# Optimization experiments

Hardware: AMD Instinct MI355X
Metric: run time of the kernel (lower is better)

The kernel has to match this reference:

```python
import jax
import jax.numpy as jnp
from jax import lax

D_MODEL = 4096
BATCH = 2
SEQ = 8192
DEPTH = 2

MEM_LEN = 256
N_MIXERS = 2
N_POOL_LAYERS = (DEPTH + N_MIXERS - 1) // N_MIXERS
N_NSA_LAYERS = DEPTH // N_MIXERS

POOL_WINDOWS = (2, 4, 8, 16)
POOL_GROUPS = len(POOL_WINDOWS)
POOL_GC = D_MODEL // POOL_GROUPS

HEAD_DIM = 128
NSA_HEADS = D_MODEL // HEAD_DIM
NSA_KV_GROUPS = 4
NSA_HPG = NSA_HEADS // NSA_KV_GROUPS
NSA_BRANCHES = 3
CMP_LEN = 32
CMP_STRIDE = 16
CMP_HIDDEN = 512
SEL_BLOCK = 64
N_SELECT = 16
WINDOW = 512
NSA_Q_BLOCK = 64
Q_WIDTH = NSA_HEADS * HEAD_DIM
KV_WIDTH = NSA_BRANCHES * 2 * NSA_KV_GROUPS * HEAD_DIM
GATE_WIDTH = NSA_BRANCHES * NSA_HEADS
NSA_IN_WIDTH = Q_WIDTH + KV_WIDTH + GATE_WIDTH
FORCED_SCORE = 1e6

XA_HEADS = 4
XA_WIDTH = XA_HEADS * HEAD_DIM

D_FF = 11008
CONV_WIDTH = 3

RMS_EPS = 1e-6
NEG_BIG = -1e30


def rmsnorm(x, g):
    xf = x.astype(jnp.float32)
    y = xf * lax.rsqrt(jnp.mean(xf * xf, axis=-1, keepdims=True) + RMS_EPS)
    return (y * g.astype(jnp.float32)).astype(x.dtype)


def alibi_slopes(n):
    return 2.0 ** (-8.0 * jnp.arange(1, n + 1, dtype=jnp.float32) / n)


def masked_softmax(s, mask):
    s = jnp.where(mask, s, NEG_BIG)
    m = jnp.max(s, axis=-1, keepdims=True)
    e = jnp.exp(s - m) * mask
    return e / jnp.maximum(jnp.sum(e, axis=-1, keepdims=True), 1e-30)


def pool_mixer(h, w, scale):
    B, S, D = h.shape
    hf = h.astype(jnp.float32)
    csum = jnp.cumsum(hf, axis=1)
    t1 = jnp.arange(1, S + 1, dtype=jnp.float32)
    parts = []
    for g, win in enumerate(POOL_WINDOWS):
        c = csum[..., g * POOL_GC:(g + 1) * POOL_GC]
        c_prev = jnp.pad(c, ((0, 0), (win, 0), (0, 0)))[:, :S]
        cnt = jnp.minimum(t1, float(win))
        parts.append((c - c_prev) / cnt[None, :, None])
    pooled = jnp.concatenate(parts, axis=-1)
    d = (pooled - hf).astype(h.dtype).reshape(B, S, POOL_GROUPS, POOL_GC)
    y = jnp.einsum('bsgc,gcd->bsgd', d, w).reshape(B, S, D)
    return y * scale


def compress_blocks(raw, pos, w1, b1, w2):
    B, S, G, dh = raw.shape
    ratio = CMP_LEN // CMP_STRIDE
    nch = S // CMP_STRIDE
    nc = nch - ratio + 1
    chunks = raw.reshape(B, nch, CMP_STRIDE, G, dh)
    blocks = jnp.concatenate([chunks[:, r:r + nc] for r in range(ratio)], axis=2)
    blocks = blocks + pos[None, None, :, None, :]
    flat = blocks.transpose(0, 1, 3, 2, 4).reshape(B, nc, G, CMP_LEN * dh)
    hid = jax.nn.gelu(flat @ w1 + b1)
    return hid @ w2


def nsa_mixer(h, w_in, w_out, cmp_pos, cmp_w1, cmp_b1, cmp_w2):
    B, S, _ = h.shape
    G, J, dh = NSA_KV_GROUPS, NSA_HPG, HEAD_DIM
    proj = h @ w_in
    q = proj[..., :Q_WIDTH].reshape(B, S, G, J, dh)
    kv = proj[..., Q_WIDTH:Q_WIDTH + KV_WIDTH].reshape(B, S, NSA_BRANCHES, 2, G, dh)
    gates = jax.nn.sigmoid(proj[..., Q_WIDTH + KV_WIDTH:].astype(jnp.float32)).reshape(B, S, NSA_BRANCHES, G, J)

    k_cmp = compress_blocks(kv[:, :, 0, 0], cmp_pos[0], cmp_w1[0], cmp_b1[0], cmp_w2[0])
    v_cmp = compress_blocks(kv[:, :, 0, 1], cmp_pos[1], cmp_w1[1], cmp_b1[1], cmp_w2[1])
    nc = k_cmp.shape[1]
    ns = S // SEL_BLOCK
    n_top = min(N_SELECT, ns)
    k_sel = kv[:, :, 1, 0].reshape(B, ns, SEL_BLOCK, G, dh).transpose(0, 3, 1, 2, 4)
    v_sel = kv[:, :, 1, 1].reshape(B, ns, SEL_BLOCK, G, dh).transpose(0, 3, 1, 2, 4)
    k_win = jnp.pad(kv[:, :, 2, 0], ((0, 0), (WINDOW, 0), (0, 0), (0, 0)))
    v_win = jnp.pad(kv[:, :, 2, 1], ((0, 0), (WINDOW, 0), (0, 0), (0, 0)))

    slope_b = alibi_slopes(NSA_HEADS).reshape(G, J)[None, :, :, None, None]
    scale = HEAD_DIM ** -0.5
    cmp_start = jnp.arange(nc) * CMP_STRIDE
    cmp_end = (cmp_start + CMP_LEN - 1).astype(jnp.float32)
    sel_start = jnp.arange(ns) * SEL_BLOCK
    overlap = ((cmp_start[:, None] < sel_start[None, :] + SEL_BLOCK)
               & (cmp_start[:, None] + CMP_LEN > sel_start[None, :])).astype(jnp.float32)
    blk_ids = jnp.arange(ns)
    bi = jnp.arange(B)[:, None, None, None]
    gi = jnp.arange(G)[None, :, None, None]
    sel_off = jnp.arange(SEL_BLOCK)
    win_off = jnp.arange(WINDOW + NSA_Q_BLOCK)
    QB = NSA_Q_BLOCK

    def block(qb):
        start = qb * QB
        t = start + jnp.arange(QB)
        tf = t.astype(jnp.float32)
        q_blk = lax.dynamic_slice_in_dim(q, start, QB, axis=1)
        g_blk = lax.dynamic_slice_in_dim(gates, start, QB, axis=1)
        d_c = tf[:, None] - cmp_end[None, :]
        s_c = jnp.einsum('bqgjd,bcgd->bgjqc', q_blk, k_cmp).astype(jnp.float32) * scale - slope_b * d_c
        p_c = masked_softmax(s_c, d_c >= 0)
        o_c = jnp.einsum('bgjqc,bcgd->bqgjd', p_c.astype(v_cmp.dtype), v_cmp)
        score = jnp.einsum('bgqc,cn->bgqn', jnp.sum(p_c, axis=2), overlap)
        cur = t // SEL_BLOCK
        forced = (blk_ids[None, :] == 0) | (blk_ids[None, :] == cur[:, None]) | (blk_ids[None, :] == cur[:, None] - 1)
        future = blk_ids[None, :] > cur[:, None]
        score = jnp.where(future, -1.0, jnp.where(forced, FORCED_SCORE, score))
        _, idx = lax.top_k(score, n_top)
        kg = k_sel[bi, gi, idx].reshape(B, G, QB, n_top * SEL_BLOCK, dh)
        vg = v_sel[bi, gi, idx].reshape(B, G, QB, n_top * SEL_BLOCK, dh)
        pos = (idx[..., None] * SEL_BLOCK + sel_off).reshape(B, G, QB, n_top * SEL_BLOCK)
        d_s = (t[None, None, :, None] - pos).astype(jnp.float32)[:, :, None]
        s_s = jnp.einsum('bqgjd,bgqkd->bgjqk', q_blk, kg).astype(jnp.float32) * scale - slope_b * d_s
        p_s = masked_softmax(s_s, d_s >= 0)
        o_s = jnp.einsum('bgjqk,bgqkd->bqgjd', p_s.astype(vg.dtype), vg)
        kw = lax.dynamic_slice_in_dim(k_win, start, WINDOW + QB, axis=1)
        vw = lax.dynamic_slice_in_dim(v_win, start, WINDOW + QB, axis=1)
        pos_w = start - WINDOW + win_off
        d_w = t[:, None] - pos_w[None, :]
        mask_w = (d_w >= 0) & (d_w < WINDOW) & (pos_w[None, :] >= 0)
        s_w = jnp.einsum('bqgjd,bkgd->bgjqk', q_blk, kw).astype(jnp.float32) * scale - slope_b * d_w.astype(jnp.float32)
        p_w = masked_softmax(s_w, mask_w)
        o_w = jnp.einsum('bgjqk,bkgd->bqgjd', p_w.astype(vw.dtype), vw)
        g = g_blk[..., None]
        o = g[:, :, 0] * o_c + g[:, :, 1] * o_s + g[:, :, 2] * o_w
        return o.astype(h.dtype)

    o = lax.map(block, jnp.arange(S // QB))
    o = o.transpose(1, 0, 2, 3, 4, 5).reshape(B, S, Q_WIDTH)
    return o @ w_out


def mem_cross_attn(h, memn, wq, wkv, wo):
    B, S, _ = h.shape
    M = memn.shape[1]
    q = (h @ wq).reshape(B, S, XA_HEADS, HEAD_DIM)
    kv = (memn @ wkv).reshape(B, M, 2, XA_HEADS, HEAD_DIM)
    k, v = kv[:, :, 0], kv[:, :, 1]
    s = jnp.einsum('bshd,bmhd->bhsm', q, k).astype(jnp.float32) * (HEAD_DIM ** -0.5)
    p = jax.nn.softmax(s, axis=-1)
    o = jnp.einsum('bhsm,bmhd->bshd', p.astype(v.dtype), v).reshape(B, S, XA_WIDTH)
    return o @ wo


def conv_ffn(h, w_gu, conv_w, conv_b, w_down):
    gu = h @ w_gu
    gate, up = gu[..., :D_FF], gu[..., D_FF:]
    gp = jnp.pad(gate, ((0, 0), (CONV_WIDTH - 1, 0), (0, 0)))
    gate = conv_w[0] * gp[:, :-2] + conv_w[1] * gp[:, 1:-1] + conv_w[2] * gp[:, 2:] + conv_b
    return (jax.nn.silu(gate) * up) @ w_down


def setup_inputs(seed: int = 0) -> dict:
    key = jax.random.key(seed)
    ks = jax.random.split(key, 24)
    f32 = jnp.float32

    def nrm(k, shape, s):
        return jax.random.normal(k, shape, f32) * s

    return {
        "x": nrm(ks[0], (BATCH, SEQ, D_MODEL), 1.0),
        "mem": nrm(ks[1], (BATCH, MEM_LEN, D_MODEL), 1.0),
        "ln_mix": 1.0 + nrm(ks[2], (DEPTH, 2, D_MODEL), 0.05),
        "ln_xa": 1.0 + nrm(ks[3], (DEPTH, 2, D_MODEL), 0.05),
        "ln_ffn": 1.0 + nrm(ks[4], (DEPTH, 2, D_MODEL), 0.05),
        "mem_norm": 1.0 + nrm(ks[5], (D_MODEL,), 0.05),
        "pool_w": nrm(ks[6], (N_POOL_LAYERS, POOL_GROUPS, POOL_GC, POOL_GC), POOL_GC ** -0.5),
        "pool_scale": 1.0 + nrm(ks[7], (N_POOL_LAYERS, D_MODEL), 0.1),
        "nsa_w_in": nrm(ks[8], (N_NSA_LAYERS, D_MODEL, NSA_IN_WIDTH), D_MODEL ** -0.5),
        "nsa_w_out": nrm(ks[9], (N_NSA_LAYERS, Q_WIDTH, D_MODEL), Q_WIDTH ** -0.5),
        "nsa_cmp_pos": nrm(ks[10], (N_NSA_LAYERS, 2, CMP_LEN, HEAD_DIM), 0.5),
        "nsa_cmp_w1": nrm(ks[11], (N_NSA_LAYERS, 2, CMP_LEN * HEAD_DIM, CMP_HIDDEN), (CMP_LEN * HEAD_DIM) ** -0.5),
        "nsa_cmp_b1": nrm(ks[12], (N_NSA_LAYERS, 2, CMP_HIDDEN), 0.01),
        "nsa_cmp_w2": nrm(ks[13], (N_NSA_LAYERS, 2, CMP_HIDDEN, HEAD_DIM), CMP_HIDDEN ** -0.5),
        "xa_wq": nrm(ks[14], (DEPTH, D_MODEL, XA_WIDTH), D_MODEL ** -0.5),
        "xa_wkv": nrm(ks[15], (DEPTH, D_MODEL, 2 * XA_WIDTH), D_MODEL ** -0.5),
        "xa_wo": nrm(ks[16], (DEPTH, XA_WIDTH, D_MODEL), XA_WIDTH ** -0.5),
        "ffn_w_gu": nrm(ks[17], (DEPTH, D_MODEL, 2 * D_FF), D_MODEL ** -0.5),
        "ffn_conv_w": nrm(ks[18], (DEPTH, CONV_WIDTH, D_FF), CONV_WIDTH ** -0.5),
        "ffn_conv_b": nrm(ks[19], (DEPTH, D_FF), 0.01),
        "ffn_w_down": nrm(ks[20], (DEPTH, D_FF, D_MODEL), D_FF ** -0.5),
    }


def reference(x, mem, ln_mix, ln_xa, ln_ffn, mem_norm, pool_w, pool_scale, nsa_w_in, nsa_w_out,
              nsa_cmp_pos, nsa_cmp_w1, nsa_cmp_b1, nsa_cmp_w2, xa_wq, xa_wkv, xa_wo,
              ffn_w_gu, ffn_conv_w, ffn_conv_b, ffn_w_down):
    memn = rmsnorm(mem, mem_norm)
    h = x
    for i in range(DEPTH):
        j = i // N_MIXERS
        a = rmsnorm(h, ln_mix[i, 0])
        if i % N_MIXERS == 0:
            a = pool_mixer(a, pool_w[j], pool_scale[j])
        else:
            a = nsa_mixer(a, nsa_w_in[j], nsa_w_out[j], nsa_cmp_pos[j], nsa_cmp_w1[j],
                          nsa_cmp_b1[j], nsa_cmp_w2[j])
        h = h + rmsnorm(a, ln_mix[i, 1])
        c = mem_cross_attn(rmsnorm(h, ln_xa[i, 0]), memn, xa_wq[i], xa_wkv[i], xa_wo[i])
        h = h + rmsnorm(c, ln_xa[i, 1])
        f = conv_ffn(rmsnorm(h, ln_ffn[i, 0]), ffn_w_gu[i], ffn_conv_w[i], ffn_conv_b[i], ffn_w_down[i])
        h = h + rmsnorm(f, ln_ffn[i, 1])
    return h
```

## Files before the change

### kernel.hip

```cpp
#include <hip/hip_runtime.h>
#include <cstdio>
#include <cstdint>

#ifndef MK_N_LAUNCHES
#define MK_N_LAUNCHES 1
#endif

#define GAS __attribute__((address_space(1)))
#define LAS __attribute__((address_space(3)))
typedef unsigned short bf16_t;
typedef short bf16x8 __attribute__((ext_vector_type(8)));
typedef short s16x4 __attribute__((ext_vector_type(4)));
typedef float f32x4 __attribute__((ext_vector_type(4)));
typedef float f32x2 __attribute__((ext_vector_type(2)));
typedef float f32x16 __attribute__((ext_vector_type(16)));
typedef unsigned u32x4 __attribute__((ext_vector_type(4)));
typedef unsigned u32x2 __attribute__((ext_vector_type(2)));

constexpr int NWAVES = 8, NTHR = 512;
constexpr int BATCH = 2, SEQ = 8192, DM = 4096, MTOK = BATCH * SEQ;
constexpr int MEMLEN = 256, MMEM = BATCH * MEMLEN;
constexpr int PGC = 1024;
constexpr int HD = 128, NSA_G = 4, NSA_J = 8;
constexpr int QW = 4096, KVW = 3072, GW_ = 96, NSA_INW = QW + KVW + GW_;
// ... 14 lines not shown
constexpr size_t WS_CMPW2 = 107 * MiB;
constexpr size_t WS_XAQ = 108 * MiB;
constexpr size_t WS_XAKV = 116 * MiB;
constexpr size_t WS_XAO = 132 * MiB;
constexpr size_t WS_WGU = 140 * MiB;
constexpr size_t WS_WDN = 484 * MiB;
constexpr size_t WS_HN = 656 * MiB;
constexpr size_t WS_Y = 784 * MiB;
constexpr size_t WS_SSP = 912 * MiB;
constexpr size_t WS_XR = 916 * MiB;
constexpr size_t WS_CMPB = 916 * MiB + 512 * 1024;
constexpr size_t WS_MEMN = 917 * MiB;
constexpr size_t WS_KVMEM = 921 * MiB;
constexpr size_t WS_QX = 923 * MiB;
constexpr size_t WS_OX = 939 * MiB;
constexpr size_t WS_GU = 955 * MiB;
constexpr size_t WS_ACT = 1643 * MiB;
constexpr size_t WS_NQ = 1987 * MiB;
constexpr size_t WS_NKV = 2115 * MiB;
constexpr size_t WS_GATES = 2212 * MiB;
constexpr size_t WS_HID = 2218 * MiB;
constexpr size_t WS_KVC = 2226 * MiB;
constexpr size_t WS_NO = 2228 * MiB;
constexpr size_t WS_END = 2356 * MiB;
constexpr int CW_BAR = 4096;

constexpr int RING_BYTES = 131072;
constexpr int LDSCTL_OFF = RING_BYTES, MISC_OFF = LDSCTL_OFF + 320;
constexpr int LDS_BYTES = 147456;

#define LDS_WAIT() asm volatile("s_waitcnt lgkmcnt(0)" ::: "memory")
#define VM_WAIT() asm volatile("s_waitcnt vmcnt(0)" ::: "memory")
__device__ __forceinline__ unsigned cvtpk(float lo, float hi) { unsigned r; asm volatile("v_cvt_pk_bf16_f32 %0, %1, %2" : "=v"(r) : "v"(lo), "v"(hi)); return r; }
__device__ __forceinline__ float bflo(unsigned w) { return __uint_as_float(w << 16); }
__device__ __forceinline__ float bfhi(unsigned w) { return __uint_as_float(w & 0xffff0000u); }
__device__ __forceinline__ int otid() { int t; asm volatile("v_mov_b32 %0, %1" : "=v"(t) : "v"((int)threadIdx.x)); return t; }
__device__ __forceinline__ float wave_sum(float v) {
#pragma unroll
    for (int o = 1; o < 64; o <<= 1) v += __shfl_xor(v, o);
    return v;
}
#define DPPF(v, ctrl) __int_as_float(__builtin_amdgcn_update_dpp(__float_as_int(v), __float_as_int(v), (ctrl), 0xF, 0xF, false))
__device__ __forceinline__ float wave_max(float v) {
    v = fmaxf(v, DPPF(v, 0xB1)); v = fmaxf(v, DPPF(v, 0x4E)); v = fmaxf(v, DPPF(v, 0x141)); v = fmaxf(v, DPPF(v, 0x140));
    v = fmaxf(v, DPPF(v, 0x142)); v = fmaxf(v, DPPF(v, 0x143));
    return __int_as_float(__builtin_amdgcn_readlane(__float_as_int(v), 63));
}
// ... 411 lines not shown
}

__device__ __forceinline__ void phase_cmp2(Frame& F) {
    const int tid = otid(), lane = tid & 63, wave = __builtin_amdgcn_readfirstlane(tid >> 6);
    const int gw = F.bid * NWAVES + wave, NGW = F.G * NWAVES;
    const bf16_t* HID = (const bf16_t*)(F.ws + WS_HID); const bf16_t* W2 = (const bf16_t*)(F.ws + WS_CMPW2); bf16_t* KVC = (bf16_t*)(F.ws + WS_KVC);
    for (int r = gw; r < 2 * 4096; r += NGW) { const int kv = r >> 12;
        const bf16_t* h = HID + (size_t)r * CMP_HID; const bf16_t* wa = W2 + ((size_t)kv * HD + 2 * lane) * CMP_HID; const bf16_t* wb = wa + CMP_HID;
        float s0 = 0.f, s1 = 0.f;
#pragma unroll 4
        for (int k = 0; k < CMP_HID; k += 8) { float hf[8], a[8], b[8]; unpack8(*(const u32x4*)(h + k), hf); unpack8(*(const u32x4*)(wa + k), a); unpack8(*(const u32x4*)(wb + k), b);
#pragma unroll
            for (int j = 0; j < 8; ++j) { s0 += hf[j] * a[j]; s1 += hf[j] * b[j]; } }
        if ((r & 511) == 511) { s0 = 0.f; s1 = 0.f; }
        *(unsigned*)(KVC + (size_t)r * HD + 2 * lane) = cvtpk(s0, s1);
    }
}


namespace att {
constexpr int SHM = 16384;
constexpr int V_OFF = 0, K_OFF = 2 * SHM;
constexpr int SG_OFF = 65536, SL_OFF = SG_OFF + 16384, SELW_OFF = SL_OFF + 16384, TL_OFF = SELW_OFF + 512;
#define KSWZ(row, colB) ((row) * 256 + ((colB) ^ (((row) & 7) << 4)))
#define SBAR() __builtin_amdgcn_sched_barrier(0)
__device__ __forceinline__ int v_st(int k, int c) { const int kk = (k & ~0xC) | ((k & 4) << 1) | ((k & 8) >> 1); return ((kk >> 3) * 4 + (c >> 5)) * 512 + ((kk & 7) * 32 + (c & 31)) * 2; }
__device__ __forceinline__ int v_rd_base(int lane) { return ((lane & 3) << 3) | (((lane >> 2) & 3) << 6) | (((lane >> 4) & 1) << 5) | (((lane >> 5) & 1) << 8); }
constexpr int v_rd_off(int d0, int ks, int half) { return d0 * 512 + ks * 4096 + half * 2048; }
__device__ __forceinline__ int crow(int r, int hi) { return (r & 3) + 8 * (r >> 2) + 4 * hi; }

__device__ __forceinline__ void qkt(f32x16& p0, f32x16& p1, const LAS unsigned char* lds  , int r32, int hi, const bf16x8 (&qr)[8]) {
#pragma unroll
    for (int r = 0; r < 16; ++r) { p0[r] = 0.f; p1[r] = 0.f; }
    const LAS unsigned char* kb[4];
#pragma unroll
    for (int dd = 0; dd < 4; ++dd) kb[dd] = lds + KSWZ(r32, (dd * 16 + hi * 8) * 2);
#pragma unroll
    for (int d0 = 0; d0 < 8; ++d0) { const LAS unsigned char* a = kb[d0 & 3] + (d0 >> 2) * 128;
        const bf16x8 b0 = *(const LAS bf16x8*)a;
        const bf16x8 b1 = *(const LAS bf16x8*)(a + 32 * 256);
        p0 = __builtin_amdgcn_mfma_f32_32x32x16_bf16(b0, qr[d0], p0, 0, 0, 0);
        p1 = __builtin_amdgcn_mfma_f32_32x32x16_bf16(b1, qr[d0], p1, 0, 0, 0); }
}
__device__ __forceinline__ void pv_tile(f32x16 (&o)[4], int vb0  , bf16x8 pa0, bf16x8 pa1, bf16x8 pa2, bf16x8 pa3) {
#define TRRD(dst, off) asm volatile("ds_read_b64_tr_b16 %0, %1 offset:%2" : "=&v"(dst) : "v"(vb0), "i"(off) : "memory")
#define PV_D0(d0) do { s16x4 l0, l1, l2, l3, h0, h1, h2, h3; constexpr int b_ = v_rd_off(d0, 0, 0); \
// ... 75 lines not shown
                } \
                bf16x8 pa0, pa1, pa2, pa3; \
                PK4(e0, 0, pa0); PK4(e0, 8, pa1); PK4(e1, 0, pa2); PK4(e1, 8, pa3); \
                SBAR(); pv_tile(o, vb0 + (BUF) * SHM, pa0, pa1, pa2, pa3); \
            } \
        } \
        if (more_) { VM_WAIT(); A_WRITE((BUF) ^ 1); } \
        __syncthreads(); } while (0)
#define PK4(P, B_, OUT) do { unsigned a0 = cvtpk(P[B_ + 0], P[B_ + 1]), a1 = cvtpk(P[B_ + 2], P[B_ + 3]); \
        unsigned b0 = cvtpk(P[B_ + 4], P[B_ + 5]), b1 = cvtpk(P[B_ + 6], P[B_ + 7]); \
        auto r0 = __builtin_amdgcn_permlane32_swap(a0, b0, false, false); auto r1 = __builtin_amdgcn_permlane32_swap(a1, b1, false, false); \
        u32x4 w = {r0[0], r1[0], r0[1], r1[1]}; OUT = *reinterpret_cast<bf16x8*>(&w); } while (0)
    if (NT <= 0) return;
    { const int k0 = KEY0(0); A_LOAD(k0); VM_WAIT(); A_WRITE(0); }
    __syncthreads();
#pragma unroll 1
    for (int i = 0; i < NT; ++i) { const int buf = i & 1; A_STEP(i, buf); }
#undef PK4
#undef A_STEP
#undef A_WRITE
#undef A_LOAD
#undef KEY0
}
#define ATT_STORE_O(ROWPTR_EXPR) do { \
    _Pragma("unroll") for (int r = 0; r < 16; ++r) { const int orow = att::crow(r, hi); bf16_t* op_ = (ROWPTR_EXPR); \
        _Pragma("unroll") for (int d0 = 0; d0 < 4; ++d0) { const float v = o[d0][r]; const float vn = __shfl_xor(v, 1); \
            if ((r32 & 1) == 0) *(unsigned*)(op_ + d0 * 32 + r32) = cvtpk(v, vn); } } } while (0)
}

__device__ __forceinline__ void phase_xattn(Frame& F, int L) {
    const bf16_t* QX = (const bf16_t*)(F.ws + WS_QX); const bf16_t* KVM = (const bf16_t*)(F.ws + WS_KVMEM) + (size_t)L * MMEM * 2 * XAW; bf16_t* OX = (bf16_t*)(F.ws + WS_OX);
    for (int u = F.bid; u < BATCH * 4 * (SEQ / 256); u += F.G) {
        const int tid = otid(), lane = tid & 63, r32 = lane & 31, hi = lane >> 5, wave = __builtin_amdgcn_readfirstlane(tid >> 6);
        const int qb = u % (SEQ / 256), hd = (u / (SEQ / 256)) & 3, b = u / (4 * (SEQ / 256));
        const int t = qb * 256 + wave * 32 + r32; const size_t row = (size_t)b * SEQ + t;
        bf16x8 qr[8];
#pragma unroll
        for (int d0 = 0; d0 < 8; ++d0) qr[d0] = *(const bf16x8*)(QX + row * XAW + hd * HD + d0 * 16 + hi * 8);
        const bf16_t* Kp = KVM + (size_t)b * MEMLEN * 2 * XAW + hd * HD; const bf16_t* Vp = Kp + XAW;
        f32x16 o[4];
#pragma unroll
        for (int d0 = 0; d0 < 4; ++d0)
#pragma unroll
            for (int r = 0; r < 16; ++r) o[d0][r] = 0.f;
        float m = -1e30f, l = 0.f;
        att::attn_pass<0, 1>(F.lds, Kp, Vp, 2 * XAW, MEMLEN / 64, 0, qr, m, l, 1.f, 1.f, o, 0, 0.f, 0);
// ... 7 lines not shown
    const bf16_t* NQ = (const bf16_t*)(F.ws + WS_NQ); const bf16_t* NKV = (const bf16_t*)(F.ws + WS_NKV); const bf16_t* KVC = (const bf16_t*)(F.ws + WS_KVC);
    const float* GT = (const float*)(F.ws + WS_GATES); bf16_t* NO = (bf16_t*)(F.ws + WS_NO);
    LAS unsigned char* lds = F.lds;
    LAS float* SG = (LAS float*)(lds + att::SG_OFF); LAS float* SL = (LAS float*)(lds + att::SL_OFF);
    LAS unsigned* SELW = (LAS unsigned*)(lds + att::SELW_OFF); LAS int* TL = (LAS int*)(lds + att::TL_OFF);
    constexpr int NQB = SEQ / 32, NUNITS = BATCH * NSA_G * NQB;
    for (int u = F.bid; u < NUNITS; u += F.G) {
        const int tid = otid(), lane = tid & 63, r32 = lane & 31, hi = lane >> 5, wave = __builtin_amdgcn_readfirstlane(tid >> 6);
        const int qb = NQB - 1 - u / (BATCH * NSA_G), bg = u % (BATCH * NSA_G), b = bg >> 2, g = bg & 3;
        const int t0 = qb * 32, tokl = 4 * wave + (r32 >> 3), j = r32 & 7, t = t0 + tokl, head = g * 8 + j;
        const size_t row = (size_t)b * SEQ + t;
        const float sl2 = __builtin_amdgcn_exp2f(-0.25f * (float)(head + 1)) * LOG2E;
        bf16x8 qr[8];
#pragma unroll
        for (int d0 = 0; d0 < 8; ++d0) qr[d0] = *(const bf16x8*)(NQ + row * QW + head * HD + d0 * 16 + hi * 8);
        const float g_c = GT[row * GW_ + head], g_s = GT[row * GW_ + 32 + head], g_w = GT[row * GW_ + 64 + head];
        for (int i = tid; i < 8192; i += NTHR) SG[i] = 0.f;
        __syncthreads();
        f32x16 o[4];
#pragma unroll
        for (int d0 = 0; d0 < 4; ++d0)
#pragma unroll
            for (int r = 0; r < 16; ++r) o[d0][r] = 0.f;
#ifndef NSA_NO_CMP
        { const bf16_t* Kc = KVC + (size_t)(bg * 512) * HD; const bf16_t* Vc = KVC + (size_t)(4096 + bg * 512) * HD;
          const int NTc = t0 / 1024 + 1; float m = -1e30f, l = 0.f;
          att::attn_pass<1, 1>(lds, Kc, Vc, HD, NTc, 0, qr, m, l, g_c, 0.f, o, t, sl2, tokl);
          const float invl = l > 0.f ? 1.0f / l : 0.f;
          att::attn_pass<1, 2>(lds, Kc, Vc, HD, NTc, 0, qr, m, l, g_c, invl, o, t, sl2, tokl); }
#endif
        for (int i4 = 0; i4 < 4; ++i4) {
            const int tk = 4 * wave + i4, cur = (t0 + tk) >> 6, n0 = lane, n1 = lane + 64;
            const float s0 = SG[tk * 128 + n0] + (n0 > 0 ? SL[tk * 128 + n0 - 1] : 0.f), s1 = SG[tk * 128 + n1] + SL[tk * 128 + n1 - 1];
            float v0 = n0 > cur ? -2.f : ((n0 == 0 || n0 == cur || n0 == cur - 1) ? 1e6f : s0);
            float v1 = n1 > cur ? -2.f : ((n1 == cur || n1 == cur - 1) ? 1e6f : s1);
            unsigned w0 = 0u, w1 = 0u, w2 = 0u, w3 = 0u;
            for (int k = 0; k < 16; ++k) {
                const float mx = wave_max(fmaxf(v0, v1));
                if (!(mx > -1.f)) break;
                const unsigned long long b0 = __ballot(v0 == mx); int n;
                if (b0) n = __builtin_ctzll(b0); else { const unsigned long long b1 = __ballot(v1 == mx); if (!b1) break; n = 64 + __builtin_ctzll(b1); }
                const unsigned bit = 1u << (n & 31);
                if (n < 32) w0 |= bit; else if (n < 64) w1 |= bit; else if (n < 96) w2 |= bit; else w3 |= bit;
                if (n < 64) { if (lane == n) v0 = -2.f; } else { if (lane == n - 64) v1 = -2.f; }
            }
            if (lane == 0) { SELW[tk * 4 + 0] = w0; SELW[tk * 4 + 1] = w1; SELW[tk * 4 + 2] = w2; SELW[tk * 4 + 3] = w3; }
        }
        __syncthreads();
        if (wave == 0) {
            unsigned u0 = 0u, u1 = 0u;
            for (int tk = 0; tk < 32; ++tk) { u0 |= (SELW[tk * 4 + (lane >> 5)] >> (lane & 31)) & 1u; u1 |= (SELW[tk * 4 + 2 + (lane >> 5)] >> (lane & 31)) & 1u; }
            const unsigned long long b0 = __ballot(u0 != 0u), b1 = __ballot(u1 != 0u), lt = (1ull << lane) - 1ull; const int c0 = __builtin_popcountll(b0);
            if (u0) TL[__builtin_popcountll(b0 & lt)] = lane;
            if (u1) TL[c0 + __builtin_popcountll(b1 & lt)] = 64 + lane;
            if (lane == 0) TL[128] = c0 + __builtin_popcountll(b1);
        }
        __syncthreads();
#ifndef NSA_NO_SEL
        { const int NTs = TL[128]; const bf16_t* Ks = NKV + ((size_t)((((1 * 2 + 0) * 2 + b) * 4 + g)) * SEQ) * HD; const bf16_t* Vs = NKV + ((size_t)((((1 * 2 + 1) * 2 + b) * 4 + g)) * SEQ) * HD;
          float m = -1e30f, l = 0.f;
          att::attn_pass<2, 1>(lds, Ks, Vs, HD, NTs, 0, qr, m, l, g_s, 0.f, o, t, sl2, tokl);
          const float invl = l > 0.f ? 1.0f / l : 0.f;
          att::attn_pass<2, 2>(lds, Ks, Vs, HD, NTs, 0, qr, m, l, g_s, invl, o, t, sl2, tokl); }
#endif
#ifndef NSA_NO_WIN
        { const int jlo = (t0 - 511 > 0 ? t0 - 511 : 0) >> 6, jhi = (t0 + 31) >> 6, NTw = jhi - jlo + 1;
          const bf16_t* Kw = NKV + ((size_t)((((2 * 2 + 0) * 2 + b) * 4 + g)) * SEQ) * HD; const bf16_t* Vw = NKV + ((size_t)((((2 * 2 + 1) * 2 + b) * 4 + g)) * SEQ) * HD;
          float m = -1e30f, l = 0.f;
          att::attn_pass<3, 1>(lds, Kw, Vw, HD, NTw, jlo * 64, qr, m, l, g_w, 0.f, o, t, sl2, tokl);
          const float invl = l > 0.f ? 1.0f / l : 0.f;
          att::attn_pass<3, 2>(lds, Kw, Vw, HD, NTw, jlo * 64, qr, m, l, g_w, invl, o, t, sl2, tokl); }
#endif
        ATT_STORE_O(NO + ((size_t)b * SEQ + t0 + 4 * wave + (orow >> 3)) * QW + (g * 8 + (orow & 7)) * HD);
    }
}

constexpr int NPH = 30;
__global__ void __launch_bounds__(NTHR, 2) mk_fwd(Args args) {
    extern __shared__ __attribute__((aligned(16))) unsigned char lds_raw[];
    Frame F;
    F.lds = (LAS unsigned char*)lds_raw;
    F.MISC = (volatile LAS unsigned*)(F.lds + MISC_OFF);
    F.G = gridDim.x; F.bid = blockIdx.x; F.ws = args.ws; F.out = args.out;
    F.ctl = (unsigned*)(args.ws + WS_CTL);
    for (int u = threadIdx.x; u < (LDS_BYTES - LDSCTL_OFF) / 4; u += NTHR) ((LAS unsigned*)(F.lds + LDSCTL_OFF))[u] = 0u;
    __syncthreads();
    const int lo = args.ph_lo, hi = args.ph_hi;
    XcdBarrier bar; bar.bar = F.ctl + CW_BAR; bar.x = 0; bar.st = nullptr;
    if (hi - lo > 1) bar = xcd_barrier_post(F.ctl + CW_BAR, F.MISC + 8);
#ifndef PH_MASK
#define PH_MASK 0xffffffffu
#endif
#define EN(i) ((PH_MASK >> (i)) & 1u)
#define IN(k) (lo <= (k) && (k) < hi)
#define SEAM(k) do { if ((k) + 1 < hi) xcd_barrier(bar); } while (0)
    unsigned char* ws = args.ws;
    bf16_t* HN = (bf16_t*)(ws + WS_HN); bf16_t* Yb = (bf16_t*)(ws + WS_Y); float* SSP = (float*)(ws + WS_SSP);

    if (EN(0) && IN(0)) { phase_p0(F, args); SEAM(0); }
    if (EN(1) && IN(1)) {
        {
            pg8::Gemm g{(const bf16_t*)(ws + WS_MEMN), (const bf16_t*)(ws + WS_XAKV), DM, DM, 0, 0}; pg8::StaticOrder S; S.init(MMEM, 2 * 2 * XAW, F.G, F.bid);
            pg8::EpiPlain E{(bf16_t*)(ws + WS_KVMEM), 2 * XAW, 2 * XAW, (size_t)MMEM * 2 * XAW};
            pg8::gemm_phase<pg8::EpiPlain>(F.lds, g, S, E);
        }
        phase_poolprep(F, args);
        {
            const int idx = F.bid * NTHR + otid();
            if (idx < 2 * CMP_HID) { const float* part = (const float*)(ws + WS_CMPB + 65536); float s = args.in[IN_CMP_B1][idx];
                for (int ks = 0; ks < 16; ++ks) s += part[((idx >> 9) * 16 + ks) * CMP_HID + (idx & 511)];
                ((float*)(ws + WS_CMPB))[idx] = s; }
        }
        SEAM(1);
    }
#pragma unroll 1
    for (int L = 0; L < 2; ++L) {
        const int pb = 2 + 14 * L;
        const float* ln_mix = args.in[IN_LN_MIX] + (size_t)L * 2 * DM; const float* ln_xa = args.in[IN_LN_XA] + (size_t)L * 2 * DM; const float* ln_ffn = args.in[IN_LN_FFN] + (size_t)L * 2 * DM;
        if (L == 0) {
            if (EN(2) && IN(pb)) {
                pg8::Gemm g{HN, (const bf16_t*)(ws + WS_POOLW), DM, PGC, 4, (size_t)PGC}; pg8::StaticOrder S; S.init(MTOK, DM, F.G, F.bid);
                pg8::EpiY E{Yb, DM, args.in[IN_POOL_SCALE], SSP, 64};
                pg8::gemm_phase<pg8::EpiY>(F.lds, g, S, E);
                SEAM(pb);
            }
        } else {
            if (EN(3) && IN(pb)) {
                pg8::Gemm g{HN, (const bf16_t*)(ws + WS_NSAIN), DM, DM, 0, 0}; pg8::StaticOrder S; S.init(MTOK, NSA_INP, F.G, F.bid);
                pg8::EpiNsaIn E{(bf16_t*)(ws + WS_NQ), (bf16_t*)(ws + WS_NKV), (float*)(ws + WS_GATES)};
                pg8::gemm_phase<pg8::EpiNsaIn>(F.lds, g, S, E);
                SEAM(pb);
            }
            if (EN(4) && IN(pb + 1)) {
                pg8::Gemm g{(const bf16_t*)(ws + WS_NKV), (const bf16_t*)(ws + WS_CMPW1), 2048, 4096, 2, (size_t)8 * SEQ * HD}; pg8::StaticOrder S; S.init(4096, 2 * CMP_HID, F.G, F.bid);
                pg8::EpiGelu E{(bf16_t*)(ws + WS_HID), CMP_HID, (const float*)(ws + WS_CMPB), CMP_HID, (size_t)4096 * CMP_HID};
                pg8::gemm_phase<pg8::EpiGelu>(F.lds, g, S, E);
                SEAM(pb + 1);
            }
            if (EN(5) && IN(pb + 2)) { phase_cmp2(F); SEAM(pb + 2); }
            if (EN(6) && IN(pb + 3)) { phase_nsa(F); SEAM(pb + 3); }
            if (EN(7) && IN(pb + 4)) {
                pg8::Gemm g{(const bf16_t*)(ws + WS_NO), (const bf16_t*)(ws + WS_NSAOUT), QW, QW, 0, 0}; pg8::StaticOrder S; S.init(MTOK, DM, F.G, F.bid);
                pg8::EpiY E{Yb, DM, nullptr, SSP, 64};
                pg8::gemm_phase<pg8::EpiY>(F.lds, g, S, E);
                SEAM(pb + 4);
            }
        }
        if (EN(8) && IN(pb + 5)) { phase_resid(F, L == 0 ? args.in[IN_X] : (const float*)F.out, ln_mix + DM, ln_xa); SEAM(pb + 5); }
        if (EN(9) && IN(pb + 6)) {
            pg8::Gemm g{HN, (const bf16_t*)(ws + WS_XAQ) + (size_t)L * XAW * DM, DM, DM, 0, 0}; pg8::StaticOrder S; S.init(MTOK, XAW, F.G, F.bid);
            pg8::EpiPlain E{(bf16_t*)(ws + WS_QX), XAW, 0, 0};
            pg8::gemm_phase<pg8::EpiPlain>(F.lds, g, S, E);
            SEAM(pb + 6);
        }
        if (EN(10) && IN(pb + 7)) { phase_xattn(F, L); SEAM(pb + 7); }
        if (EN(11) && IN(pb + 8)) {
            pg8::Gemm g{(const bf16_t*)(ws + WS_OX), (const bf16_t*)(ws + WS_XAO) + (size_t)L * DM * XAW, XAW, XAW, 0, 0}; pg8::StaticOrder S; S.init(MTOK, DM, F.G, F.bid);
            pg8::EpiY E{Yb, DM, nullptr, SSP, 64};
            pg8::gemm_phase<pg8::EpiY>(F.lds, g, S, E);
            SEAM(pb + 8);
        }
        if (EN(12) && IN(pb + 9)) { phase_resid(F, (const float*)F.out, ln_xa + DM, ln_ffn); SEAM(pb + 9); }
        if (EN(13) && IN(pb + 10)) {
            pg8::Gemm g{HN, (const bf16_t*)(ws + WS_WGU) + (size_t)L * DFF2 * DM, DM, DM, 0, 0}; pg8::StaticOrder S; S.init(MTOK, DFF2, F.G, F.bid);
            pg8::EpiPlain E{(bf16_t*)(ws + WS_GU), DFF2, 0, 0};
            pg8::gemm_phase<pg8::EpiPlain>(F.lds, g, S, E);
            SEAM(pb + 10);
        }
        if (EN(14) && IN(pb + 11)) { phase_act(F, args.in[IN_FFN_CONVW] + (size_t)L * 3 * DFF, args.in[IN_FFN_CONVB] + (size_t)L * DFF); SEAM(pb + 11); }
        if (EN(15) && IN(pb + 12)) {
            pg8::Gemm g{(const bf16_t*)(ws + WS_ACT), (const bf16_t*)(ws + WS_WDN) + (size_t)L * DM * DFF, DFF, DFF, 0, 0}; pg8::StaticOrder S; S.init(MTOK, DM, F.G, F.bid);
            pg8::EpiY E{Yb, DM, nullptr, SSP, 64};
            pg8::gemm_phase<pg8::EpiY>(F.lds, g, S, E);
            SEAM(pb + 12);
        }
        if (EN(16) && IN(pb + 13)) { phase_resid(F, (const float*)F.out, ln_ffn + DM, L == 0 ? args.in[IN_LN_MIX] + (size_t)2 * DM : nullptr); SEAM(pb + 13); }
    }
#undef IN
#undef EN
#undef SEAM
}

extern "C" void kernel_launch(void* const* d_in, const int* in_sizes, int n_in, void* d_out, int out_size, void* d_ws, size_t ws_size, hipStream_t stream) {
    static int grid = 0;
    if (grid == 0) {
        if (n_in != 21 || in_sizes[0] != MTOK * DM || out_size != MTOK * DM || ws_size < WS_END) {
            fprintf(stderr, "kernel_launch: unexpected shapes (n_in %d, in0 %d, out %d, ws %zu; need ws >= %zu); nothing launched\n", n_in, n_in > 0 ? in_sizes[0] : -1, out_size, ws_size, (size_t)WS_END); grid = -1; return; }
        int dev = 0, cus = 0, per_cu = 0;
        if (hipGetDevice(&dev) != hipSuccess || hipDeviceGetAttribute(&cus, hipDeviceAttributeMultiprocessorCount, dev) != hipSuccess) { fprintf(stderr, "kernel_launch: device query failed\n"); grid = -1; return; }
        if (hipFuncSetAttribute((const void*)mk_fwd, hipFuncAttributeMaxDynamicSharedMemorySize, LDS_BYTES) != hipSuccess) { fprintf(stderr, "kernel_launch: hipFuncSetAttribute failed\n"); grid = -1; return; }
        if (hipOccupancyMaxActiveBlocksPerMultiprocessor(&per_cu, (const void*)mk_fwd, NTHR, LDS_BYTES) != hipSuccess || per_cu < 1)
            fprintf(stderr, "kernel_launch: note: occupancy query reports %d workgroups per CU\n", per_cu);
        (void)hipGetLastError();
        grid = cus;
    }
    if (grid < 0) return;
    if (hipMemsetAsync((char*)d_ws + WS_CTL, 0, CTL_ZERO_BYTES, stream) != hipSuccess) { fprintf(stderr, "kernel_launch: memset failed\n"); return; }
    Args a{};
    for (int i = 0; i < 21; ++i) a.in[i] = (const float*)d_in[i];
// ... 15 lines not shown
```

Baseline: 12.01 ms.

## Use single-pass online softmax for NSA window and selected branches

Replaces the two-pass softmax (one pass for max and sum, one for the weighted sum) in the sliding-window and selected-block NSA branches with a single-pass online softmax. Rescaling is skipped unless the running max grows past a threshold, and the per-branch gated output is stashed in global workspace so the branches can run in sequence. The window branch now runs before the compressed branch. This roughly halves the K loads and QK^T MFMA work for those branches, at the cost of stash traffic to global memory and extra rescale logic. Debug macros for repeating phases were also added, but they are off by default.

Result: faster. 11.73 ms (-2.3%).

```diff
diff --git a/kernel.hip b/kernel.hip
--- a/kernel.hip
+++ b/kernel.hip
@@ -60,7 +60,8 @@
 constexpr size_t WS_HID = 2218 * MiB;
 constexpr size_t WS_KVC = 2226 * MiB;
 constexpr size_t WS_NO = 2228 * MiB;
-constexpr size_t WS_END = 2356 * MiB;
+constexpr size_t WS_STASH = 2356 * MiB;
+constexpr size_t WS_END = 2420 * MiB;
 constexpr int CW_BAR = 4096;
 
 constexpr int RING_BYTES = 131072;
@@ -518,6 +519,8 @@
 constexpr int SHM = 16384;
 constexpr int V_OFF = 0, K_OFF = 2 * SHM;
 constexpr int SG_OFF = 65536, SL_OFF = SG_OFF + 16384, SELW_OFF = SL_OFF + 16384, TL_OFF = SELW_OFF + 512;
+constexpr int ALF_OFF = TL_OFF + 1024;
+constexpr float THR2 = 11.5f;
 #define KSWZ(row, colB) ((row) * 256 + ((colB) ^ (((row) & 7) << 4)))
 #define SBAR() __builtin_amdgcn_sched_barrier(0)
 __device__ __forceinline__ int v_st(int k, int c) { const int kk = (k & ~0xC) | ((k & 4) << 1) | ((k & 8) >> 1); return ((kk >> 3) * 4 + (c >> 5)) * 512 + ((kk & 7) * 32 + (c & 31)) * 2; }
@@ -639,6 +642,100 @@
 #undef A_LOAD
 #undef KEY0
 }
+
+template <int MODE>
+__device__ __forceinline__ void attn_online(LAS unsigned char* lds, const bf16_t* Kp, const bf16_t* Vp, int NT, int kb0,
+                                            const bf16x8 (&qr)[8], float& m, float& l, f32x16 (&o)[4], int t_row, int tw0, float sl2, int tokl) {
+    const int tid = otid(), lane = tid & 63, r32 = lane & 31, hi = lane >> 5, wave = __builtin_amdgcn_readfirstlane(tid >> 6);
+    const int sr = tid >> 4, sc = (tid & 15) * 8, vst0 = v_st(sr, sc), vst1 = v_st(32 + sr, sc), kws = KSWZ(sr, sc * 2);
+    const int vb0 = (int)(uintptr_t)lds + V_OFF + v_rd_base(lane);
+    const LAS int* TL = (const LAS int*)(lds + TL_OFF);
+    const LAS unsigned* SELW = (const LAS unsigned*)(lds + SELW_OFF);
+    LAS float* alf = (LAS float*)(lds + ALF_OFF) + wave * 64;
+    constexpr int pitch = HD;
+    bf16x8 st_k0, st_k1, st_v0, st_v1;
+    bf16x8 kx0, kx1, qx;
+    { const float kr = (float)r32, bh = sl2 * (1.0f / QK_C2); const unsigned bhb = cvtpk(bh, 0.f) & 0xffffu; const float bl = bh - __uint_as_float(bhb << 16);
+      u32x4 a = {hi == 0 ? cvtpk(kr, kr) : 0u, 0u, 0u, 0u}, b = {hi == 0 ? cvtpk(kr + 32.f, kr + 32.f) : 0u, 0u, 0u, 0u}, c = {hi == 0 ? cvtpk(bh, bl) : 0u, 0u, 0u, 0u};
+      kx0 = *reinterpret_cast<bf16x8*>(&a); kx1 = *reinterpret_cast<bf16x8*>(&b); qx = *reinterpret_cast<bf16x8*>(&c); }
+#define KEY0(i) ((MODE == 2) ? 64 * TL[(i)] : kb0 + 64 * (i))
+#define A_LOAD(k0_) do { st_k0 = *(const bf16x8*)(Kp + (size_t)((k0_) + sr) * pitch + sc); st_k1 = *(const bf16x8*)(Kp + (size_t)((k0_) + 32 + sr) * pitch + sc); \
+        st_v0 = *(const bf16x8*)(Vp + (size_t)((k0_) + sr) * pitch + sc); st_v1 = *(const bf16x8*)(Vp + (size_t)((k0_) + 32 + sr) * pitch + sc); } while (0)
+#define A_WRITE(bf) do { *(LAS bf16x8*)(lds + K_OFF + (bf) * SHM + kws) = st_k0; *(LAS bf16x8*)(lds + K_OFF + (bf) * SHM + kws + 32 * 256) = st_k1; \
+        *(LAS bf16x8*)(lds + V_OFF + (bf) * SHM + vst0) = st_v0; *(LAS bf16x8*)(lds + V_OFF + (bf) * SHM + vst1) = st_v1; } while (0)
+#define PK4(P, B_, OUT) do { unsigned a0 = cvtpk(P[B_ + 0], P[B_ + 1]), a1 = cvtpk(P[B_ + 2], P[B_ + 3]); \
+        unsigned b0 = cvtpk(P[B_ + 4], P[B_ + 5]), b1 = cvtpk(P[B_ + 6], P[B_ + 7]); \
+        auto r0 = __builtin_amdgcn_permlane32_swap(a0, b0, false, false); auto r1 = __builtin_amdgcn_permlane32_swap(a1, b1, false, false); \
+        u32x4 w = {r0[0], r1[0], r0[1], r1[1]}; OUT = *reinterpret_cast<bf16x8*>(&w); } while (0)
+    if (NT <= 0) return;
+    { const int k0 = KEY0(0); A_LOAD(k0); VM_WAIT(); A_WRITE(0); }
+    __syncthreads();
+#pragma unroll 1
+    for (int i = 0; i < NT; ++i) {
+        const int buf = i & 1; const bool more = i + 1 < NT; const int kcur = KEY0(i);
+        if (more) { const int kn = KEY0(i + 1); A_LOAD(kn); }
+        bool rowok = true, act = true;
+        if (MODE == 2) { const int n_ = kcur >> 6; rowok = ((SELW[tokl * 4 + (n_ >> 5)] >> (n_ & 31)) & 1u) != 0u; act = __any(rowok); }
+        if (act) {
+            f32x16 e0, e1; qkt(e0, e1, lds + K_OFF + buf * SHM, r32, hi, qr);
+            e0 = __builtin_amdgcn_mfma_f32_32x32x16_bf16(kx0, qx, e0, 0, 0, 0);
+            e1 = __builtin_amdgcn_mfma_f32_32x32x16_bf16(kx1, qx, e1, 0, 0, 0);
+            SBAR();
+            const float NEG = -__builtin_inff();
+            const float tb = rowok ? -sl2 * (float)(t_row - kcur) : NEG;
+#pragma unroll
+            for (int r = 0; r < 16; ++r) { e0[r] = fmaf(e0[r], QK_C2, tb); e1[r] = fmaf(e1[r], QK_C2, tb); }
+            const bool interior = (MODE == 3) ? (kcur + 63 <= tw0 && kcur >= tw0 + 3 - 511) : (kcur + 63 <= tw0);
+            if (!interior) {
+                constexpr unsigned W = (MODE == 3) ? 512u : 0x7fffffffu;
+                const int dqa = t_row - kcur - 4 * hi, dqb = dqa - 32;
+#pragma unroll
+                for (int r = 0; r < 16; ++r) { const int c = (r & 3) + 8 * (r >> 2);
+                    if ((unsigned)(dqa - c) >= W) e0[r] = NEG;
+                    if ((unsigned)(dqb - c) >= W) e1[r] = NEG; }
+            }
+            float pmax = e0[0];
+#pragma unroll
+            for (int r = 1; r < 16; ++r) pmax = fmaxf(pmax, e0[r]);
+#pragma unroll
+            for (int r = 0; r < 16; ++r) pmax = fmaxf(pmax, e1[r]);
+            { auto rr = __builtin_amdgcn_permlane32_swap(__float_as_uint(pmax), __float_as_uint(pmax), false, false); pmax = fmaxf(__uint_as_float(rr[0]), __uint_as_float(rr[1])); }
+            float mn, alpha;
+            if (__all((pmax - m) <= THR2)) { mn = m; alpha = 1.f; }
+            else { mn = fmaxf(m, pmax); alpha = __builtin_amdgcn_exp2f(m - mn); m = mn; }
+            float ps = 0.f;
+#pragma unroll
+            for (int r = 0; r < 16; ++r) { e0[r] = __builtin_amdgcn_exp2f(e0[r] - mn); e1[r] = __builtin_amdgcn_exp2f(e1[r] - mn); ps += e0[r] + e1[r]; }
+            { auto rr = __builtin_amdgcn_permlane32_swap(__float_as_uint(ps), __float_as_uint(ps), false, false); ps = __uint_as_float(rr[0]) + __uint_as_float(rr[1]); }
+            l = l * alpha + ps;
+            if (__any(alpha < 1.f)) { if (hi == 0) alf[r32] = alpha; asm volatile("s_waitcnt lgkmcnt(0)" ::: "memory");
+#pragma unroll
+                for (int r = 0; r < 16; ++r) { const float a_ = alf[crow(r, hi)];
+#pragma unroll
+                    for (int d0 = 0; d0 < 4; ++d0) o[d0][r] *= a_; }
+                asm volatile("s_waitcnt lgkmcnt(0)" ::: "memory"); }
+            bf16x8 pa0, pa1, pa2, pa3;
+            PK4(e0, 0, pa0); PK4(e0, 8, pa1); PK4(e1, 0, pa2); PK4(e1, 8, pa3);
+            SBAR(); pv_tile(o, vb0 + buf * SHM, pa0, pa1, pa2, pa3);
+        }
+        if (more) { VM_WAIT(); A_WRITE(buf ^ 1); }
+        __syncthreads();
+    }
+#undef PK4
+#undef A_WRITE
+#undef A_LOAD
+#undef KEY0
+}
+__device__ __forceinline__ void scale_rows(LAS unsigned char* lds, f32x16 (&o)[4], float fac, int wave, int r32, int hi) {
+    LAS float* alf = (LAS float*)(lds + ALF_OFF) + wave * 64;
+    if (hi == 0) alf[r32] = fac;
+    asm volatile("s_waitcnt lgkmcnt(0)" ::: "memory");
+#pragma unroll
+    for (int r = 0; r < 16; ++r) { const float a_ = alf[crow(r, hi)];
+#pragma unroll
+        for (int d0 = 0; d0 < 4; ++d0) o[d0][r] *= a_; }
+    asm volatile("s_waitcnt lgkmcnt(0)" ::: "memory");
+}
 #define ATT_STORE_O(ROWPTR_EXPR) do { \
     _Pragma("unroll") for (int r = 0; r < 16; ++r) { const int orow = att::crow(r, hi); bf16_t* op_ = (ROWPTR_EXPR); \
         _Pragma("unroll") for (int d0 = 0; d0 < 4; ++d0) { const float v = o[d0][r]; const float vn = __shfl_xor(v, 1); \
@@ -692,13 +789,17 @@
         for (int d0 = 0; d0 < 4; ++d0)
 #pragma unroll
             for (int r = 0; r < 16; ++r) o[d0][r] = 0.f;
-#ifndef NSA_NO_CMP
+        const int tw0 = t0 + 4 * wave;
+        { const int jlo = (t0 - 511 > 0 ? t0 - 511 : 0) >> 6, jhi = (t0 + 31) >> 6, NTw = jhi - jlo + 1;
+          const bf16_t* Kw = NKV + ((size_t)((((2 * 2 + 0) * 2 + b) * 4 + g)) * SEQ) * HD; const bf16_t* Vw = NKV + ((size_t)((((2 * 2 + 1) * 2 + b) * 4 + g)) * SEQ) * HD;
+          float m = -1e30f, l = 0.f;
+          att::attn_online<3>(lds, Kw, Vw, NTw, jlo * 64, qr, m, l, o, t, tw0, sl2, tokl);
+          att::scale_rows(lds, o, l > 0.f ? g_w / l : 0.f, wave, r32, hi); }
         { const bf16_t* Kc = KVC + (size_t)(bg * 512) * HD; const bf16_t* Vc = KVC + (size_t)(4096 + bg * 512) * HD;
           const int NTc = t0 / 1024 + 1; float m = -1e30f, l = 0.f;
           att::attn_pass<1, 1>(lds, Kc, Vc, HD, NTc, 0, qr, m, l, g_c, 0.f, o, t, sl2, tokl);
           const float invl = l > 0.f ? 1.0f / l : 0.f;
           att::attn_pass<1, 2>(lds, Kc, Vc, HD, NTc, 0, qr, m, l, g_c, invl, o, t, sl2, tokl); }
-#endif
         for (int i4 = 0; i4 < 4; ++i4) {
             const int tk = 4 * wave + i4, cur = (t0 + tk) >> 6, n0 = lane, n1 = lane + 64;
             const float s0 = SG[tk * 128 + n0] + (n0 > 0 ? SL[tk * 128 + n0 - 1] : 0.f), s1 = SG[tk * 128 + n1] + SL[tk * 128 + n1 - 1];
@@ -725,22 +826,20 @@
             if (u1) TL[c0 + __builtin_popcountll(b1 & lt)] = 64 + lane;
             if (lane == 0) TL[128] = c0 + __builtin_popcountll(b1);
         }
+        float* stash = (float*)(F.ws + WS_STASH) + ((size_t)(F.bid * NWAVES + wave) * 64) * 64 + lane;
+#pragma unroll
+        for (int d0 = 0; d0 < 4; ++d0)
+#pragma unroll
+            for (int r = 0; r < 16; ++r) { stash[(d0 * 16 + r) * 64] = o[d0][r]; o[d0][r] = 0.f; }
         __syncthreads();
-#ifndef NSA_NO_SEL
         { const int NTs = TL[128]; const bf16_t* Ks = NKV + ((size_t)((((1 * 2 + 0) * 2 + b) * 4 + g)) * SEQ) * HD; const bf16_t* Vs = NKV + ((size_t)((((1 * 2 + 1) * 2 + b) * 4 + g)) * SEQ) * HD;
           float m = -1e30f, l = 0.f;
-          att::attn_pass<2, 1>(lds, Ks, Vs, HD, NTs, 0, qr, m, l, g_s, 0.f, o, t, sl2, tokl);
-          const float invl = l > 0.f ? 1.0f / l : 0.f;
-          att::attn_pass<2, 2>(lds, Ks, Vs, HD, NTs, 0, qr, m, l, g_s, invl, o, t, sl2, tokl); }
-#endif
-#ifndef NSA_NO_WIN
-        { const int jlo = (t0 - 511 > 0 ? t0 - 511 : 0) >> 6, jhi = (t0 + 31) >> 6, NTw = jhi - jlo + 1;
-          const bf16_t* Kw = NKV + ((size_t)((((2 * 2 + 0) * 2 + b) * 4 + g)) * SEQ) * HD; const bf16_t* Vw = NKV + ((size_t)((((2 * 2 + 1) * 2 + b) * 4 + g)) * SEQ) * HD;
-          float m = -1e30f, l = 0.f;
-          att::attn_pass<3, 1>(lds, Kw, Vw, HD, NTw, jlo * 64, qr, m, l, g_w, 0.f, o, t, sl2, tokl);
-          const float invl = l > 0.f ? 1.0f / l : 0.f;
-          att::attn_pass<3, 2>(lds, Kw, Vw, HD, NTw, jlo * 64, qr, m, l, g_w, invl, o, t, sl2, tokl); }
-#endif
+          att::attn_online<2>(lds, Ks, Vs, NTs, 0, qr, m, l, o, t, tw0, sl2, tokl);
+          att::scale_rows(lds, o, l > 0.f ? g_s / l : 0.f, wave, r32, hi); }
+#pragma unroll
+        for (int d0 = 0; d0 < 4; ++d0)
+#pragma unroll
+            for (int r = 0; r < 16; ++r) o[d0][r] += stash[(d0 * 16 + r) * 64];
         ATT_STORE_O(NO + ((size_t)b * SEQ + t0 + 4 * wave + (orow >> 3)) * QW + (g * 8 + (orow & 7)) * HD);
     }
 }
@@ -762,13 +861,18 @@
 #define PH_MASK 0xffffffffu
 #endif
 #define EN(i) ((PH_MASK >> (i)) & 1u)
+#ifndef REP_MASK
+#define REP_MASK 0u
+#endif
+#define REPS(i) (1 + (int)((REP_MASK >> (i)) & 1u))
 #define IN(k) (lo <= (k) && (k) < hi)
 #define SEAM(k) do { if ((k) + 1 < hi) xcd_barrier(bar); } while (0)
     unsigned char* ws = args.ws;
     bf16_t* HN = (bf16_t*)(ws + WS_HN); bf16_t* Yb = (bf16_t*)(ws + WS_Y); float* SSP = (float*)(ws + WS_SSP);
 
-    if (EN(0) && IN(0)) { phase_p0(F, args); SEAM(0); }
+    if (EN(0) && IN(0)) { for (int rep_ = 0; rep_ < REPS(0); ++rep_) { phase_p0(F, args); } SEAM(0); }
     if (EN(1) && IN(1)) {
+        _Pragma("unroll 1") for (int rep_ = 0; rep_ < REPS(1); ++rep_) {
         {
             pg8::Gemm g{(const bf16_t*)(ws + WS_MEMN), (const bf16_t*)(ws + WS_XAKV), DM, DM, 0, 0}; pg8::StaticOrder S; S.init(MMEM, 2 * 2 * XAW, F.G, F.bid);
             pg8::EpiPlain E{(bf16_t*)(ws + WS_KVMEM), 2 * XAW, 2 * XAW, (size_t)MMEM * 2 * XAW};
@@ -781,6 +885,7 @@
                 for (int ks = 0; ks < 16; ++ks) s += part[((idx >> 9) * 16 + ks) * CMP_HID + (idx & 511)];
                 ((float*)(ws + WS_CMPB))[idx] = s; }
         }
+        }
         SEAM(1);
     }
 #pragma unroll 1
@@ -789,62 +894,78 @@
         const float* ln_mix = args.in[IN_LN_MIX] + (size_t)L * 2 * DM; const float* ln_xa = args.in[IN_LN_XA] + (size_t)L * 2 * DM; const float* ln_ffn = args.in[IN_LN_FFN] + (size_t)L * 2 * DM;
         if (L == 0) {
             if (EN(2) && IN(pb)) {
+                _Pragma("unroll 1") for (int rep_ = 0; rep_ < REPS(2); ++rep_) {
                 pg8::Gemm g{HN, (const bf16_t*)(ws + WS_POOLW), DM, PGC, 4, (size_t)PGC}; pg8::StaticOrder S; S.init(MTOK, DM, F.G, F.bid);
                 pg8::EpiY E{Yb, DM, args.in[IN_POOL_SCALE], SSP, 64};
                 pg8::gemm_phase<pg8::EpiY>(F.lds, g, S, E);
+                }
                 SEAM(pb);
             }
         } else {
             if (EN(3) && IN(pb)) {
+                _Pragma("unroll 1") for (int rep_ = 0; rep_ < REPS(3); ++rep_) {
                 pg8::Gemm g{HN, (const bf16_t*)(ws + WS_NSAIN), DM, DM, 0, 0}; pg8::StaticOrder S; S.init(MTOK, NSA_INP, F.G, F.bid);
                 pg8::EpiNsaIn E{(bf16_t*)(ws + WS_NQ), (bf16_t*)(ws + WS_NKV), (float*)(ws + WS_GATES)};
                 pg8::gemm_phase<pg8::EpiNsaIn>(F.lds, g, S, E);
+                }
                 SEAM(pb);
             }
             if (EN(4) && IN(pb + 1)) {
+                _Pragma("unroll 1") for (int rep_ = 0; rep_ < REPS(4); ++rep_) {
                 pg8::Gemm g{(const bf16_t*)(ws + WS_NKV), (const bf16_t*)(ws + WS_CMPW1), 2048, 4096, 2, (size_t)8 * SEQ * HD}; pg8::StaticOrder S; S.init(4096, 2 * CMP_HID, F.G, F.bid);
                 pg8::EpiGelu E{(bf16_t*)(ws + WS_HID), CMP_HID, (const float*)(ws + WS_CMPB), CMP_HID, (size_t)4096 * CMP_HID};
                 pg8::gemm_phase<pg8::EpiGelu>(F.lds, g, S, E);
+                }
                 SEAM(pb + 1);
             }
-            if (EN(5) && IN(pb + 2)) { phase_cmp2(F); SEAM(pb + 2); }
-            if (EN(6) && IN(pb + 3)) { phase_nsa(F); SEAM(pb + 3); }
+            if (EN(5) && IN(pb + 2)) { for (int rep_ = 0; rep_ < REPS(5); ++rep_) { phase_cmp2(F); } SEAM(pb + 2); }
+            if (EN(6) && IN(pb + 3)) { for (int rep_ = 0; rep_ < REPS(6); ++rep_) { phase_nsa(F); } SEAM(pb + 3); }
             if (EN(7) && IN(pb + 4)) {
+                _Pragma("unroll 1") for (int rep_ = 0; rep_ < REPS(7); ++rep_) {
                 pg8::Gemm g{(const bf16_t*)(ws + WS_NO), (const bf16_t*)(ws + WS_NSAOUT), QW, QW, 0, 0}; pg8::StaticOrder S; S.init(MTOK, DM, F.G, F.bid);
                 pg8::EpiY E{Yb, DM, nullptr, SSP, 64};
                 pg8::gemm_phase<pg8::EpiY>(F.lds, g, S, E);
+                }
                 SEAM(pb + 4);
             }
         }
-        if (EN(8) && IN(pb + 5)) { phase_resid(F, L == 0 ? args.in[IN_X] : (const float*)F.out, ln_mix + DM, ln_xa); SEAM(pb + 5); }
+        if (EN(8) && IN(pb + 5)) { for (int rep_ = 0; rep_ < REPS(8); ++rep_) { phase_resid(F, L == 0 ? args.in[IN_X] : (const float*)F.out, ln_mix + DM, ln_xa); } SEAM(pb + 5); }
         if (EN(9) && IN(pb + 6)) {
+            _Pragma("unroll 1") for (int rep_ = 0; rep_ < REPS(9); ++rep_) {
             pg8::Gemm g{HN, (const bf16_t*)(ws + WS_XAQ) + (size_t)L * XAW * DM, DM, DM, 0, 0}; pg8::StaticOrder S; S.init(MTOK, XAW, F.G, F.bid);
             pg8::EpiPlain E{(bf16_t*)(ws + WS_QX), XAW, 0, 0};
             pg8::gemm_phase<pg8::EpiPlain>(F.lds, g, S, E);
+            }
             SEAM(pb + 6);
         }
-        if (EN(10) && IN(pb + 7)) { phase_xattn(F, L); SEAM(pb + 7); }
+        if (EN(10) && IN(pb + 7)) { for (int rep_ = 0; rep_ < REPS(10); ++rep_) { phase_xattn(F, L); } SEAM(pb + 7); }
         if (EN(11) && IN(pb + 8)) {
+            _Pragma("unroll 1") for (int rep_ = 0; rep_ < REPS(11); ++rep_) {
             pg8::Gemm g{(const bf16_t*)(ws + WS_OX), (const bf16_t*)(ws + WS_XAO) + (size_t)L * DM * XAW, XAW, XAW, 0, 0}; pg8::StaticOrder S; S.init(MTOK, DM, F.G, F.bid);
             pg8::EpiY E{Yb, DM, nullptr, SSP, 64};
             pg8::gemm_phase<pg8::EpiY>(F.lds, g, S, E);
+            }
             SEAM(pb + 8);
         }
-        if (EN(12) && IN(pb + 9)) { phase_resid(F, (const float*)F.out, ln_xa + DM, ln_ffn); SEAM(pb + 9); }
+        if (EN(12) && IN(pb + 9)) { for (int rep_ = 0; rep_ < REPS(12); ++rep_) { phase_resid(F, (const float*)F.out, ln_xa + DM, ln_ffn); } SEAM(pb + 9); }
         if (EN(13) && IN(pb + 10)) {
+            _Pragma("unroll 1") for (int rep_ = 0; rep_ < REPS(13); ++rep_) {
             pg8::Gemm g{HN, (const bf16_t*)(ws + WS_WGU) + (size_t)L * DFF2 * DM, DM, DM, 0, 0}; pg8::StaticOrder S; S.init(MTOK, DFF2, F.G, F.bid);
             pg8::EpiPlain E{(bf16_t*)(ws + WS_GU), DFF2, 0, 0};
             pg8::gemm_phase<pg8::EpiPlain>(F.lds, g, S, E);
+            }
             SEAM(pb + 10);
         }
-        if (EN(14) && IN(pb + 11)) { phase_act(F, args.in[IN_FFN_CONVW] + (size_t)L * 3 * DFF, args.in[IN_FFN_CONVB] + (size_t)L * DFF); SEAM(pb + 11); }
+        if (EN(14) && IN(pb + 11)) { for (int rep_ = 0; rep_ < REPS(14); ++rep_) { phase_act(F, args.in[IN_FFN_CONVW] + (size_t)L * 3 * DFF, args.in[IN_FFN_CONVB] + (size_t)L * DFF); } SEAM(pb + 11); }
         if (EN(15) && IN(pb + 12)) {
+            _Pragma("unroll 1") for (int rep_ = 0; rep_ < REPS(15); ++rep_) {
             pg8::Gemm g{(const bf16_t*)(ws + WS_ACT), (const bf16_t*)(ws + WS_WDN) + (size_t)L * DM * DFF, DFF, DFF, 0, 0}; pg8::StaticOrder S; S.init(MTOK, DM, F.G, F.bid);
             pg8::EpiY E{Yb, DM, nullptr, SSP, 64};
             pg8::gemm_phase<pg8::EpiY>(F.lds, g, S, E);
+            }
             SEAM(pb + 12);
         }
-        if (EN(16) && IN(pb + 13)) { phase_resid(F, (const float*)F.out, ln_ffn + DM, L == 0 ? args.in[IN_LN_MIX] + (size_t)2 * DM : nullptr); SEAM(pb + 13); }
+        if (EN(16) && IN(pb + 13)) { for (int rep_ = 0; rep_ < REPS(16); ++rep_) { phase_resid(F, (const float*)F.out, ln_ffn + DM, L == 0 ? args.in[IN_LN_MIX] + (size_t)2 * DM : nullptr); } SEAM(pb + 13); }
     }
 #undef IN
 #undef EN
```
